# Optimization experiments

Measured on AMD Instinct MI355X. Metric: run time of the kernel, lower is better.

## Reference

```python
"""One inference step (DEPTH layers) of a hybrid chunk-causal streaming encoder.

Each layer: sandwich RMSNorm around a parallel-head-group token mixer and a ConvFFN.
The mixer applies ONE combined input projection whose columns are split among three head groups:
  A) forgetting attention (FoX), 8 heads x 64: per-frame causal softmax attention with a
     cumulative log-forget bias, no other positional encoding;
  B) chunked spatial-gating MLP (gMLP SGU), 4 channel groups x 64: u * (W_s v + b) over
     128-position chunks, W_s masked block-lower-triangular at CHUNK=64 granularity;
  C) memory cross-attention, 4 heads x 64, into 256 memory tokens.
Group outputs are RMS-normalised per group, concatenated and mixed by ONE output projection.
Channel mixer: gated MLP with a causal depthwise convolution (width 3) on the activated branch.

Inputs: x_prompt (BATCH, SEQ, D_MODEL), x_sample (DEC_BATCH, DEC_SEQ, D_MODEL),
  mem_prompt (BATCH, 256, D_MODEL),
  cache_fox_k / cache_fox_v (DEPTH, DEC_BATCH, PAST_LEN, 8, 64), cache_fox_logf (DEPTH, DEC_BATCH, PAST_LEN, 8),
  cache_mem_k / cache_mem_v (DEPTH, DEC_BATCH, 256, 4, 64), cache_ffn_conv (DEPTH, DEC_BATCH, 2, FFN_DIM),
  then per-layer weights stacked on a leading DEPTH axis.
Output tuple:
  y_prompt (BATCH, SEQ, D_MODEL), y_sample (DEC_BATCH, DEC_SEQ, D_MODEL),
  new_fox_k_prompt, new_fox_v_prompt (DEPTH, BATCH, SEQ, 8, 64), new_fox_logf_prompt (DEPTH, BATCH, SEQ, 8),
  new_mem_k_prompt, new_mem_v_prompt (DEPTH, BATCH, 256, 4, 64), new_ffn_conv_prompt (DEPTH, BATCH, 2, FFN_DIM),
  new_fox_k_sample, new_fox_v_sample (DEPTH, DEC_BATCH, DEC_SEQ, 8, 64), new_fox_logf_sample (DEPTH, DEC_BATCH, DEC_SEQ, 8),
  new_gmlp_v_sample (DEPTH, DEC_BATCH, DEC_SEQ, 256), new_ffn_conv_sample (DEPTH, DEC_BATCH, 2, FFN_DIM).
"""
import jax, jax.numpy as jnp
from jax import lax

D_MODEL = 1024
BATCH = 8
SEQ = 2048
DEPTH = 2
DEC_BATCH = 16
DEC_SEQ = 16
PAST_LEN = 1024

CHUNK = 64
MIX_WIDTH = D_MODEL
HEAD_DIM = 64
FOX_WIDTH = MIX_WIDTH // 2
FOX_HEADS = FOX_WIDTH // HEAD_DIM
SGU_WIDTH = MIX_WIDTH // 4
SGU_GROUPS = 4
SGU_GROUP_DIM = SGU_WIDTH // SGU_GROUPS
GMLP_CHUNK = 128
MEM_WIDTH = MIX_WIDTH // 4
MEM_HEADS = 4
MEM_HEAD_DIM = MEM_WIDTH // MEM_HEADS
N_MEM = 256
FFN_DIM = 2816
CONV_WIDTH = 3
Q_BLOCK = 128
RMS_EPS = 1e-6
NEG_INF = -1e30
IN_COLS = 3 * FOX_WIDTH + FOX_HEADS + 2 * SGU_WIDTH + MEM_WIDTH
SPLITS = (FOX_WIDTH, 2 * FOX_WIDTH, 3 * FOX_WIDTH, 3 * FOX_WIDTH + FOX_HEADS,
          3 * FOX_WIDTH + FOX_HEADS + 2 * SGU_WIDTH)


def rmsnorm(x, g):
    xf = x.astype(jnp.float32)
    y = xf * lax.rsqrt(jnp.mean(xf * xf, axis=-1, keepdims=True) + RMS_EPS)
    return (y * g.astype(jnp.float32)).astype(x.dtype)


def fox_attend(q, k, v, c_q, c_k, pos_q, pos_k):
    s = jnp.einsum('bqhd,bkhd->bhqk', q, k, preferred_element_type=jnp.float32) * (HEAD_DIM ** -0.5)
    s = s + jnp.swapaxes(c_q, 1, 2)[:, :, :, None] - jnp.swapaxes(c_k, 1, 2)[:, :, None, :]
    mask = pos_k[None, :] <= pos_q[:, None]
    s = jnp.where(mask[None, None], s, NEG_INF)
    p = jax.nn.softmax(s, axis=-1)
    return jnp.einsum('bhqk,bkhd->bqhd', p.astype(v.dtype), v)


def fox_prompt(q, k, v, c):
    B, S, H, Dh = q.shape
    nb = S // Q_BLOCK
    pos = jnp.arange(S)
    qb = q.reshape(B, nb, Q_BLOCK, H, Dh).transpose(1, 0, 2, 3, 4)
    cb = c.reshape(B, nb, Q_BLOCK, H).transpose(1, 0, 2, 3)
    pb = pos.reshape(nb, Q_BLOCK)
    out = lax.map(lambda blk: fox_attend(blk[0], k, v, blk[1], c, blk[2], pos), (qb, cb, pb))
    return out.transpose(1, 0, 2, 3, 4).reshape(B, S, H * Dh)


def spatial_gating(gm, w_s, b_s, g_sgu, L):
    z = jax.nn.gelu(gm)
    u, vv = jnp.split(z, 2, axis=-1)
    vv = rmsnorm(vv, g_sgu)
    B, T, _ = vv.shape
    idx = jnp.arange(GMLP_CHUNK)
    mask = (idx[None, :] // CHUNK) <= (idx[:, None] // CHUNK)
    w = jnp.where(mask[None], w_s, 0.0)[:, :L, :L]
    vc = vv.reshape(B, T // L, L, SGU_GROUPS, SGU_GROUP_DIM)
    mixed = jnp.einsum('gij,bcjgd->bcigd', w, vc) + b_s[:, :L].T[None, None, :, :, None]
    return u * mixed.reshape(B, T, SGU_WIDTH), vv


def memory_kv(mem, g_mem, w_mem_kv):
    B, N, _ = mem.shape
    kv = rmsnorm(mem, g_mem) @ w_mem_kv
    mk, mv = jnp.split(kv, 2, axis=-1)
    return (mk.reshape(B, N, MEM_HEADS, MEM_HEAD_DIM), mv.reshape(B, N, MEM_HEADS, MEM_HEAD_DIM))


def memory_attend(q, k, v):
    s = jnp.einsum('bqhd,bkhd->bhqk', q, k, preferred_element_type=jnp.float32) * (MEM_HEAD_DIM ** -0.5)
    p = jax.nn.softmax(s, axis=-1)
    return jnp.einsum('bhqk,bkhd->bqhd', p.astype(v.dtype), v)


def causal_dwconv(a_ext, w, b):
    T = a_ext.shape[1] - (CONV_WIDTH - 1)
    out = b + w[0] * a_ext[:, 0:T]
    for i in range(1, CONV_WIDTH):
        out = out + w[i] * a_ext[:, i:i + T]
    return out


def trunk_layer(x, mem_k, mem_v, hist, p):
    (g_pre_mix, w_in, b_forget, w_s, b_s, g_sgu, g_group_out, w_out, g_post_mix,
     g_pre_ffn, w_up, w_dw, b_dw, w_down, g_post_ffn) = p
    B, T, _ = x.shape
    h = rmsnorm(x, g_pre_mix)
    q, k, v, fg, gm, qm = jnp.split(h @ w_in, SPLITS, axis=-1)
    q = q.reshape(B, T, FOX_HEADS, HEAD_DIM)
    k = k.reshape(B, T, FOX_HEADS, HEAD_DIM)
    v = v.reshape(B, T, FOX_HEADS, HEAD_DIM)
    logf = jax.nn.log_sigmoid((fg + b_forget).astype(jnp.float32))
    if hist is None:
        c = jnp.cumsum(logf, axis=1)
        fox = fox_prompt(q, k, v, c)
        L = GMLP_CHUNK
        a_hist = jnp.zeros((B, CONV_WIDTH - 1, FFN_DIM), x.dtype)
    else:
        hk, hv, hlogf, a_hist = hist
        P = hk.shape[1]
        c = jnp.cumsum(jnp.concatenate([hlogf.astype(jnp.float32), logf], axis=1), axis=1)
        fox = fox_attend(q, jnp.concatenate([hk, k], axis=1), jnp.concatenate([hv, v], axis=1),
                         c[:, P:], c, P + jnp.arange(T), jnp.arange(P + T)).reshape(B, T, FOX_WIDTH)
        L = T
    sgu, v_rows = spatial_gating(gm, w_s, b_s, g_sgu, L)
    mem = memory_attend(qm.reshape(B, T, MEM_HEADS, MEM_HEAD_DIM), mem_k, mem_v).reshape(B, T, MEM_WIDTH)
    mixed = jnp.concatenate([
        rmsnorm(fox, g_group_out[:FOX_WIDTH]),
        rmsnorm(sgu, g_group_out[FOX_WIDTH:FOX_WIDTH + SGU_WIDTH]),
        rmsnorm(mem, g_group_out[FOX_WIDTH + SGU_WIDTH:])], axis=-1)
    x = x + rmsnorm(mixed @ w_out, g_post_mix)
    h2 = rmsnorm(x, g_pre_ffn)
    a, lin = jnp.split(h2 @ w_up, 2, axis=-1)
    a_ext = jnp.concatenate([a_hist.astype(a.dtype), a], axis=1)
    ffn = (jax.nn.silu(causal_dwconv(a_ext, w_dw, b_dw)) * lin) @ w_down
    x = x + rmsnorm(ffn, g_post_ffn)
    return x, (k, v, logf.astype(x.dtype), v_rows, a_ext[:, -(CONV_WIDTH - 1):])


def setup_inputs(seed: int = 0) -> dict:
    key = jax.random.key(seed)
    ks = jax.random.split(key, 32)
    nrm = lambda i, shape, s=1.0: s * jax.random.normal(ks[i], shape, jnp.float32)
    gain = lambda i, shape: 1.0 + 0.1 * jax.random.normal(ks[i], shape, jnp.float32)
    return {
        'x_prompt': nrm(0, (BATCH, SEQ, D_MODEL)),
        'x_sample': nrm(1, (DEC_BATCH, DEC_SEQ, D_MODEL)),
        'mem_prompt': nrm(2, (BATCH, N_MEM, D_MODEL)),
        'cache_fox_k': nrm(3, (DEPTH, DEC_BATCH, PAST_LEN, FOX_HEADS, HEAD_DIM)),
        'cache_fox_v': nrm(4, (DEPTH, DEC_BATCH, PAST_LEN, FOX_HEADS, HEAD_DIM)),
        'cache_fox_logf': jax.nn.log_sigmoid(3.0 + nrm(5, (DEPTH, DEC_BATCH, PAST_LEN, FOX_HEADS))),
        'cache_mem_k': nrm(6, (DEPTH, DEC_BATCH, N_MEM, MEM_HEADS, MEM_HEAD_DIM)),
        'cache_mem_v': nrm(7, (DEPTH, DEC_BATCH, N_MEM, MEM_HEADS, MEM_HEAD_DIM)),
        'cache_ffn_conv': nrm(8, (DEPTH, DEC_BATCH, CONV_WIDTH - 1, FFN_DIM)),
        'g_pre_mix': gain(9, (DEPTH, D_MODEL)),
        'w_in': nrm(10, (DEPTH, D_MODEL, IN_COLS), D_MODEL ** -0.5),
        'b_forget': 3.0 + nrm(11, (DEPTH, FOX_HEADS), 0.5),
        'w_spatial': nrm(12, (DEPTH, SGU_GROUPS, GMLP_CHUNK, GMLP_CHUNK), 0.5 * GMLP_CHUNK ** -0.5),
        'b_spatial': gain(13, (DEPTH, SGU_GROUPS, GMLP_CHUNK)),
        'g_sgu': gain(14, (DEPTH, SGU_WIDTH)),
        'g_mem': gain(15, (DEPTH, D_MODEL)),
        'w_mem_kv': nrm(16, (DEPTH, D_MODEL, 2 * MEM_WIDTH), D_MODEL ** -0.5),
        'g_group_out': gain(17, (DEPTH, MIX_WIDTH)),
        'w_out': nrm(18, (DEPTH, MIX_WIDTH, D_MODEL), MIX_WIDTH ** -0.5),
        'g_post_mix': gain(19, (DEPTH, D_MODEL)),
        'g_pre_ffn': gain(20, (DEPTH, D_MODEL)),
        'w_up': nrm(21, (DEPTH, D_MODEL, 2 * FFN_DIM), D_MODEL ** -0.5),
        'w_dwconv': nrm(22, (DEPTH, CONV_WIDTH, FFN_DIM), CONV_WIDTH ** -0.5),
        'b_dwconv': nrm(23, (DEPTH, FFN_DIM), 0.02),
        'w_down': nrm(24, (DEPTH, FFN_DIM, D_MODEL), FFN_DIM ** -0.5),
        'g_post_ffn': gain(25, (DEPTH, D_MODEL)),
    }


def reference(x_prompt, x_sample, mem_prompt, cache_fox_k, cache_fox_v, cache_fox_logf,
              cache_mem_k, cache_mem_v, cache_ffn_conv, g_pre_mix, w_in, b_forget, w_spatial,
              b_spatial, g_sgu, g_mem, w_mem_kv, g_group_out, w_out, g_post_mix, g_pre_ffn,
              w_up, w_dwconv, b_dwconv, w_down, g_post_ffn):
    yp, ys = x_prompt, x_sample
    pk_l, pv_l, plf_l, pmk_l, pmv_l, pconv_l = [], [], [], [], [], []
    sk_l, sv_l, slf_l, sgv_l, sconv_l = [], [], [], [], []
    for l in range(DEPTH):
        p = (g_pre_mix[l], w_in[l], b_forget[l], w_spatial[l], b_spatial[l], g_sgu[l],
             g_group_out[l], w_out[l], g_post_mix[l], g_pre_ffn[l], w_up[l], w_dwconv[l],
             b_dwconv[l], w_down[l], g_post_ffn[l])
        mk, mv = memory_kv(mem_prompt, g_mem[l], w_mem_kv[l])
        yp, (pk, pv, plf, _, pconv) = trunk_layer(yp, mk, mv, None, p)
        ys, (sk, sv, slf, sgv, sconv) = trunk_layer(
            ys, cache_mem_k[l], cache_mem_v[l],
            (cache_fox_k[l], cache_fox_v[l], cache_fox_logf[l], cache_ffn_conv[l]), p)
        pk_l.append(pk); pv_l.append(pv); plf_l.append(plf)
        pmk_l.append(mk); pmv_l.append(mv); pconv_l.append(pconv)
        sk_l.append(sk); sv_l.append(sv); slf_l.append(slf); sgv_l.append(sgv); sconv_l.append(sconv)
    return (yp, ys,
            jnp.stack(pk_l), jnp.stack(pv_l), jnp.stack(plf_l),
            jnp.stack(pmk_l), jnp.stack(pmv_l), jnp.stack(pconv_l),
            jnp.stack(sk_l), jnp.stack(sv_l), jnp.stack(slf_l),
            jnp.stack(sgv_l), jnp.stack(sconv_l))
```

## Files before the change

### kernel.hip

```cpp
#include <hip/hip_runtime.h>
#include <hip/hip_cooperative_groups.h>
#include <cstdio>
#include <cstdint>
namespace cg = cooperative_groups;
#define LAS __attribute__((address_space(3)))
typedef unsigned short us;
typedef float f32x16 __attribute__((ext_vector_type(16)));
typedef short s16x4 __attribute__((ext_vector_type(4)));

constexpr int DM = 1024, NTP = 16384, NTS = 256, NT = NTP + NTS, SEQ = 2048, NBP = 8, NBS = 16, PAST = 1024;
constexpr int INC = 2312, NIN = 2304, FF = 2816, NUP = 5632, NMEMROWS = 2048;
constexpr float LOG2E = 1.4426950408889634f, C2 = 0.125f * 1.4426950408889634f, EPS = 1e-6f;

constexpr size_t O_Y = 0, O_YS = 16777216, O_PK = 17039360, O_PV = 33816576, O_PLF = 50593792, O_PMK = 50855936, O_PMV = 51904512,
                 O_PCONV = 52953088, O_SK = 53043200, O_SV = 53305344, O_SLF = 53567488, O_SGV = 53571584, O_SCONV = 53702656, O_END = 53882880;
constexpr size_t MiB = 1u << 20;
constexpr size_t WS_WIN = 0;
constexpr size_t WS_WOUT = 10 * MiB;
constexpr size_t WS_WUP = 14 * MiB;
constexpr size_t WS_WDOWN = 36 * MiB;
constexpr size_t WS_WMEM = 47 * MiB;
constexpr size_t WS_XB = 49 * MiB;
constexpr size_t WS_MEMB = 82 * MiB;
constexpr size_t WS_MKV = 86 * MiB;
// ... 34 lines not shown
#define PG8_LAS __attribute__((address_space(3)))
typedef unsigned short bf16_t;
typedef short bf16x8 __attribute__((ext_vector_type(8)));
typedef float f32x4 __attribute__((ext_vector_type(4)));
typedef unsigned u32x4 __attribute__((ext_vector_type(4)));
constexpr int BM = 256, BK = 64, HALF = 128, HTB = HALF * BK * 2  , STAGE_BYTES = 8 * HTB, NXCD = 8, WGM = 8;

__host__ __device__ __forceinline__ int lds_byte(int r, int c) { const int st = (r >> 4) * 2 + (c >> 5), rr = r & 15, cc = c & 31, ob = rr * 64 + cc * 2; return st * 1024 + (ob ^ (((ob >> 9) & 1) << 5)); }
__host__ __device__ __forceinline__ void stage_rc(int b, int& R, int& C) { const int st = b / 1024, sb = b % 1024, swz = sb ^ (((sb >> 9) & 1) << 5); R = (st >> 1) * 16 + swz / 64; C = (st & 1) * 32 + (swz % 64) / 2; }
__host__ __device__ __forceinline__ int perm32(int rho) { const int n = rho >> 4, i = rho & 15; return 8 * (i >> 2) + 4 * n + (i & 3); }

struct Unit { int pm, pn; };
struct Gemm { const bf16_t* A; const bf16_t* Bt; int M, N, K; };

struct StaticOrder {
    int nM, nN, nwg, G, c;
    __host__ __device__ void init(int M, int N, int G_, int c_) { nM = M / BM; nN = N / BM; nwg = nM * nN; G = G_; c = c_; }
    __host__ __device__ bool next(int i, Unit& u) const {
        const long L = (long)i * G + c; if (L >= nwg) return false;
        int wgid = (int)L; { const int q = nwg / NXCD, r = nwg % NXCD, xcd = wgid % NXCD, off = wgid / NXCD; wgid = (xcd < r ? xcd * (q + 1) : r * (q + 1) + (xcd - r) * q) + off; }
        const int nig = WGM * nN, gid = wgid / nig, fm = gid * WGM, gsz = (nM - fm) < WGM ? (nM - fm) : WGM;
        u.pm = fm + ((wgid % nig) % gsz); u.pn = (wgid % nig) / gsz; return true;
    }
    __device__ __forceinline__ void a_ready(const Unit&) const {}
    __device__ __forceinline__ void done(const Unit&) const {}
};
__device__ __forceinline__ unsigned cvt_pk_bf16(float lo, float hi) { unsigned r; asm volatile("v_cvt_pk_bf16_f32 %0, %1, %2" : "=v"(r) : "v"(lo), "v"(hi)); return r; }
struct EpiIn {
    static constexpr bool PERM = true, AFTER_DRAIN = false;
    int mode, l; unsigned char* ws; float* out;
    __device__ __forceinline__ void operator()(const f32x4 (&acc)[2][2][4][2], const Unit& u, int wr, int wc, int fr_, int fq_) const {
        int fr = fr_, fq = fq_; asm volatile("" : "+v"(fr), "+v"(fq));
        const int pn = u.pn;
        const float* rs = (const float*)(ws + (mode == 0 ? WS_RS : WS_RSMEM));
        bf16_t* const QB = (bf16_t*)(ws + WS_QB); bf16_t* const KB = (bf16_t*)(ws + WS_KB); bf16_t* const VB = (bf16_t*)(ws + WS_VB); bf16_t* const UB = (bf16_t*)(ws + WS_UB);
        bf16_t* const ZB = (bf16_t*)(ws + WS_ZB); bf16_t* const QMB = (bf16_t*)(ws + WS_QMB); bf16_t* const MKV = (bf16_t*)(ws + WS_MKV) + (size_t)l * NMEMROWS * 512;
        float* const oKp = out + O_PK + (size_t)l * NTP * 512; float* const oVp = out + O_PV + (size_t)l * NTP * 512; float* const oKs = out + O_SK + (size_t)l * NTS * 512; float* const oVs = out + O_SV + (size_t)l * NTS * 512;
        float* const oMK = out + O_PMK + (size_t)l * NMEMROWS * 256; float* const oMV = out + O_PMV + (size_t)l * NMEMROWS * 256;
        bf16_t* bdst; int bp; int bc; float mult = 1.f; int act = 0; float* fP = nullptr; float* fS = nullptr; int fp_ = 0, fc = 0;
        if (mode == 0) {
            if (pn < 2) { bdst = QB; bp = 512; bc = pn * 256; mult = C2; }
            else if (pn < 4) { bdst = KB; bp = 512; bc = (pn - 2) * 256; fP = oKp; fS = oKs; fp_ = 512; fc = bc; }
            else if (pn < 6) { bdst = VB; bp = 512; bc = (pn - 4) * 256; fP = oVp; fS = oVs; fp_ = 512; fc = bc; }
            else if (pn == 6) { bdst = UB; bp = 256; bc = 0; act = 1; }
            else if (pn == 7) { bdst = ZB; bp = 256; bc = 0; act = 1; }
            else { bdst = QMB; bp = 256; bc = 0; mult = C2; }
        } else { bdst = MKV; bp = 512; bc = pn * 256; fP = pn ? oMV : oMK; fS = fP; fp_ = 256; fc = 0; }
#pragma unroll
        for (int ai = 0; ai < 2; ++ai)
#pragma unroll
            for (int m = 0; m < 4; ++m) {
                const int row = u.pm * BM + ai * HALF + wr * 64 + m * 16 + fr;
                const float s = rs[row] * mult;
                float* frow = nullptr;
                if (fP) frow = (mode == 0 && row >= NTP) ? fS + (size_t)(row - NTP) * fp_ + fc : fP + (size_t)row * fp_ + fc;
#pragma unroll
                for (int bj = 0; bj < 2; ++bj) {
                    const int lc = bj * HALF + wc * 32 + 8 * fq;
                    f32x4 v0 = acc[ai][bj][m][0] * s, v1 = acc[ai][bj][m][1] * s;
                    if (act) { v0 = (f32x4){gelu_tanh(v0[0]), gelu_tanh(v0[1]), gelu_tanh(v0[2]), gelu_tanh(v0[3])}; v1 = (f32x4){gelu_tanh(v1[0]), gelu_tanh(v1[1]), gelu_tanh(v1[2]), gelu_tanh(v1[3])}; }
                    if (frow) { *(f32x4*)(frow + lc) = v0; *(f32x4*)(frow + lc + 4) = v1; }
                    u32x4 w; w.x = cvt_pk_bf16(v0[0], v0[1]); w.y = cvt_pk_bf16(v0[2], v0[3]); w.z = cvt_pk_bf16(v1[0], v1[1]); w.w = cvt_pk_bf16(v1[2], v1[3]);
                    *(u32x4*)(bdst + (size_t)row * bp + bc + lc) = w;
                }
            }
    }
};
struct EpiY {
    static constexpr bool PERM = true, AFTER_DRAIN = false;
    unsigned char* ws;
    __device__ __forceinline__ void operator()(const f32x4 (&acc)[2][2][4][2], const Unit& u, int wr, int wc, int fr_, int fq_) const {
        int fr = fr_, fq = fq_; asm volatile("" : "+v"(fr), "+v"(fq));
        bf16_t* const Y = (bf16_t*)(ws + WS_Y); float* const YSQ = (float*)(ws + WS_YSQ);
#pragma unroll
        for (int ai = 0; ai < 2; ++ai)
#pragma unroll
            for (int m = 0; m < 4; ++m) {
                const int row = u.pm * BM + ai * HALF + wr * 64 + m * 16 + fr;
                float ss = 0.f;
#pragma unroll
                for (int bj = 0; bj < 2; ++bj) {
                    const int c = u.pn * BM + bj * HALF + wc * 32 + 8 * fq;
                    const f32x4 v0 = acc[ai][bj][m][0], v1 = acc[ai][bj][m][1];
                    u32x4 w; w.x = cvt_pk_bf16(v0[0], v0[1]); w.y = cvt_pk_bf16(v0[2], v0[3]); w.z = cvt_pk_bf16(v1[0], v1[1]); w.w = cvt_pk_bf16(v1[2], v1[3]);
                    *(u32x4*)(Y + (size_t)row * DM + c) = w;
                    ss += (v0[0] * v0[0] + v0[1] * v0[1]) + (v0[2] * v0[2] + v0[3] * v0[3]) + (v1[0] * v1[0] + v1[1] * v1[1]) + (v1[2] * v1[2] + v1[3] * v1[3]);
                }
                ss += __shfl_xor(ss, 16); ss += __shfl_xor(ss, 32);
                if (fq == 0) YSQ[(size_t)row * 16 + u.pn * 4 + wc] = ss;
            }
    }
};
struct EpiUp {
    static constexpr bool PERM = true, AFTER_DRAIN = false;
    unsigned char* ws; const float* wdw; const float* bdw;
    __device__ __forceinline__ void operator()(const f32x4 (&acc)[2][2][4][2], const Unit& u, int wr, int wc, int fr_, int fq_) const {
        int fr = fr_, fq = fq_; asm volatile("" : "+v"(fr), "+v"(fq));
        const int f0 = u.pn * 128 + wc * 32 + 8 * fq;
        const float* rs = (const float*)(ws + WS_RS); bf16_t* const G = (bf16_t*)(ws + WS_G);
        float* const AF = (float*)(ws + WS_AF); float* const LF = (float*)(ws + WS_LF); float* const AL = (float*)(ws + WS_AL); float* const SA = (float*)(ws + WS_SA); float* const SL = (float*)(ws + WS_SL);
        const int lane = fq * 16 + fr;
        if (u.pm == NTP / BM) {
#pragma unroll
            for (int ai = 0; ai < 2; ++ai)
#pragma unroll
                for (int m = 0; m < 4; ++m) {
                    const int lr = ai * HALF + wr * 64 + m * 16 + fr; const float s = rs[NTP + lr];
                    *(f32x4*)(SA + (size_t)lr * FF + f0) = acc[ai][0][m][0] * s; *(f32x4*)(SA + (size_t)lr * FF + f0 + 4) = acc[ai][0][m][1] * s;
                    *(f32x4*)(SL + (size_t)lr * FF + f0) = acc[ai][1][m][0] * s; *(f32x4*)(SL + (size_t)lr * FF + f0 + 4) = acc[ai][1][m][1] * s;
                }
            return;
        }
        const int src1 = (lane & 48) | ((fr - 1) & 15), src2 = (lane & 48) | ((fr - 2) & 15);
#pragma unroll
        for (int n = 0; n < 2; ++n) {
            const int fn = f0 + 4 * n;
            const f32x4 w0 = *(const f32x4*)(wdw + fn), w1 = *(const f32x4*)(wdw + FF + fn), w2 = *(const f32x4*)(wdw + 2 * FF + fn), bb = *(const f32x4*)(bdw + fn);
#pragma unroll
            for (int ai = 0; ai < 2; ++ai) {
                const int strip = u.pm * 4 + ai * 2 + wr;
                f32x4 ap = {0.f, 0.f, 0.f, 0.f};
#pragma unroll
                for (int m = 0; m < 4; ++m) {
                    const int row = u.pm * BM + ai * HALF + wr * 64 + m * 16 + fr; const float s = rs[row];
                    const f32x4 a = acc[ai][0][m][n] * s, li = acc[ai][1][m][n] * s; f32x4 gv;
#pragma unroll
                    for (int e = 0; e < 4; ++e) {
                        const float s1 = (fr == 15) ? ap[e] : a[e], s2 = (fr >= 14) ? ap[e] : a[e];
                        const float a1 = __shfl(s1, src1), a0 = __shfl(s2, src2);
                        gv[e] = silu_f(bb[e] + w0[e] * a0 + w1[e] * a1 + w2[e] * a[e]) * li[e];
                    }
                    if (m == 0 && fr < 2) {
                        *(f32x4*)(AF + ((size_t)strip * 2 + fr) * FF + fn) = a; *(f32x4*)(LF + ((size_t)strip * 2 + fr) * FF + fn) = li;
                    } else {
                        unsigned long long w = (unsigned long long)cvt_pk_bf16(gv[0], gv[1]) | ((unsigned long long)cvt_pk_bf16(gv[2], gv[3]) << 32);
                        *(unsigned long long*)(G + (size_t)row * FF + fn) = w;
                    }
                    if (m == 3 && fr >= 14) *(f32x4*)(AL + ((size_t)strip * 2 + (fr - 14)) * FF + fn) = a;
                    ap = a;
                    __builtin_amdgcn_sched_barrier(0);
                }
            }
        }
    }
};
template <class Epi, class Sched, bool ALIGN_EPI = false, bool SP2 = false>
__device__ __forceinline__ void gemm_phase(PG8_LAS unsigned char* lds, const Gemm g, const Sched& S, const Epi& E) {
    const int tid = otid(), wid = __builtin_amdgcn_readfirstlane(tid >> 6), lane = tid & 63, wr = wid >> 2, wc = wid & 3, fr = lane & 15, fq = lane >> 4;
    const int K = g.K, nt = K / BK;
    unsigned voffA[2], voffB[2];
#pragma unroll
    for (int i = 0; i < 2; ++i) { int R, C; stage_rc(tid * 16 + i * 8192, R, C); const int Rb = Epi::PERM ? ((R & ~31) + perm32(R & 31)) : R;
        voffA[i] = (unsigned)(R * K + C) * 2u; voffB[i] = (unsigned)(Rb * K + C) * 2u; }
    const size_t kstep = (size_t)(BK * 2);
    const size_t hstep = (size_t)HALF * K * 2;
    const size_t tstep = 2 * hstep;
    const unsigned ldsw = (unsigned)wid * 1024u;
    const int aoff = lds_byte(wr * 64 + fr, fq * 8), boff = lds_byte(wc * 32 + fr, fq * 8);
// ... 144 lines not shown
                                         us* XB, float* RS, const float* win_l, const float* gpre, const float* bfg, float* lfP, float* lfS, LAS float* wfg) {
    const int tid_ = otid(), lane = tid_ & 63, wid = tid_ >> 6;
    if (DO_FG) {
        __syncthreads();
#pragma unroll
        for (int i = 0; i < 2; ++i) { const int k = tid_ + 512 * i; const float g = gpre[k];
            const f32x4 wa = *(const f32x4*)(win_l + (size_t)k * INC + 1536), wb = *(const f32x4*)(win_l + (size_t)k * INC + 1540);
            wfg[0 * 1028 + k] = g * wa[0]; wfg[1 * 1028 + k] = g * wa[1]; wfg[2 * 1028 + k] = g * wa[2]; wfg[3 * 1028 + k] = g * wa[3];
            wfg[4 * 1028 + k] = g * wb[0]; wfg[5 * 1028 + k] = g * wb[1]; wfg[6 * 1028 + k] = g * wb[2]; wfg[7 * 1028 + k] = g * wb[3]; }
        __syncthreads();
    }
    for (int row = blockIdx.x * 8 + wid; row < nrows; row += gridDim.x * 8) {
        const float* xr = (row < NTP) ? xP + (size_t)row * DM : xS + (size_t)(row - NTP) * DM;
        f32x4 v[4];
#pragma unroll
        for (int j = 0; j < 4; ++j) v[j] = *(const f32x4*)(xr + 4 * lane + 256 * j);
        if (HAS_Y) {
            const f32x4* q = (const f32x4*)(YSQ + (size_t)row * 16); const f32x4 a = q[0], b = q[1], c = q[2], d = q[3];
            const float ss = ((a[0] + a[1]) + (a[2] + a[3])) + ((b[0] + b[1]) + (b[2] + b[3])) + ((c[0] + c[1]) + (c[2] + c[3])) + ((d[0] + d[1]) + (d[2] + d[3]));
            const float ry = rsqrtf(ss * (1.f / DM) + EPS);
#pragma unroll
            for (int j = 0; j < 4; ++j) { const unsigned long long yw = *(const unsigned long long*)(Y + (size_t)row * DM + 4 * lane + 256 * j);
                const f32x4 y = {bf2f((unsigned)yw & 0xffffu), bf2f(((unsigned)yw) >> 16), bf2f((unsigned)(yw >> 32) & 0xffffu), bf2f((unsigned)(yw >> 48))}; const f32x4 g = *(const f32x4*)(gpost + 4 * lane + 256 * j); v[j] = v[j] + y * ry * g; }
        }
        if (xdst) {
#pragma unroll
            for (int j = 0; j < 4; ++j) *(f32x4*)(xdst + (size_t)row * DM + 4 * lane + 256 * j) = v[j];
        }
        if (WRITE_B) {
            float s = 0.f;
#pragma unroll
            for (int j = 0; j < 4; ++j) s += (v[j][0] * v[j][0] + v[j][1] * v[j][1]) + (v[j][2] * v[j][2] + v[j][3] * v[j][3]);
            const float rs = rsqrtf(wave_sum(s) * (1.f / DM) + EPS);
            if (lane == 0) RS[row] = rs;
#pragma unroll
            for (int j = 0; j < 4; ++j) { unsigned long long o = (unsigned long long)pk2(v[j][0], v[j][1]) | ((unsigned long long)pk2(v[j][2], v[j][3]) << 32); *(unsigned long long*)(XB + (size_t)row * DM + 4 * lane + 256 * j) = o; }
            if (DO_FG) {
                float f[8];
#pragma unroll
                for (int h = 0; h < 8; ++h) { f[h] = 0.f;
#pragma unroll
                    for (int j = 0; j < 4; ++j) { const f32x4 w = *(LAS const f32x4*)(wfg + h * 1028 + 4 * lane + 256 * j); f[h] += (v[j][0] * w[0] + v[j][1] * w[1]) + (v[j][2] * w[2] + v[j][3] * w[3]); } }
#pragma unroll
                for (int h = 0; h < 8; ++h) f[h] = wave_sum(f[h]);
                if (lane < 8) {
                    float z = 0.f;
#pragma unroll
                    for (int h = 0; h < 8; ++h) if (lane == h) z = f[h];
                    z = z * rs + bfg[lane];
                    const float lf = fminf(z, 0.f) - log1pf(__expf(-fabsf(z)));
                    if (row < NTP) lfP[(size_t)row * 8 + lane] = lf; else lfS[(size_t)(row - NTP) * 8 + lane] = lf;
                }
            }
        }
    }
}

constexpr int KPB = 144, VPB = 192, FL_V0 = 64 * KPB, FL_BUF = 64 * KPB + 64 * VPB, FL_BIAS = 2 * FL_BUF, FL_MISC = FL_BIAS + 2048 * 4;
__device__ __forceinline__ void flash_unit(LAS unsigned char* lds, const us* Q, int qp, const us* K, int kp, const us* V, int vp, us* O, int op, int ntiles, int band, bool use_bias) {
    const int tid = otid(), lane = tid & 63, wid = tid >> 6, r32 = lane & 31, hi = lane >> 5;
    bf16x8 qf[4];
#pragma unroll
    for (int d0 = 0; d0 < 4; ++d0) qf[d0] = *(const bf16x8*)(Q + (size_t)(wid * 32 + r32) * qp + d0 * 16 + hi * 8);
    const int srow = tid >> 3, sch = tid & 7;
    const us* kg = K + (size_t)srow * kp + sch * 8; const us* vg = V + (size_t)srow * vp + sch * 8;
    u32x4 kreg = *(const u32x4*)kg, vreg = *(const u32x4*)vg;
    *(LAS u32x4*)(lds + srow * KPB + sch * 16) = kreg; *(LAS u32x4*)(lds + FL_V0 + srow * VPB + sch * 16) = vreg;
    __syncthreads();
    f32x16 o0 = {}, o1 = {}; float mrun = -1e30f, lrun = 0.f;
// ... 275 lines not shown
    }
    for (int v = vcu; v < 256; v += G) { const int bh = v >> 3, qb = v & 7, b = bh >> 2, h = bh & 3; const us* mkv = A_MKV + (size_t)b * 256 * 512 + h * 64;
        flash_unit(lds, A_QMB + ((size_t)b * SEQ + qb * 256) * 256 + h * 64, 256, mkv, 512, mkv + 256, 512,
                   A_CAT + ((size_t)b * SEQ + qb * 256) * DM + 768 + h * 64, DM, 4, 0, false); }
    for (int v = G - 1 - vcu; v < 128; v += G) sgu_unit(lds, v * 128, A_ZB, A_UB, A_CAT, A_WS, A_BS, A_GS);
    for (int v = vcu; v < 128; v += G) { const int b = v >> 3, h = v & 7; const size_t co = ((size_t)(l * NBS + b) * PAST) * 512 + h * 64, no = ((size_t)l * NTS + 16 * b) * 512 + h * 64;
        small_attn(lds, A_QB + (size_t)(NTP + 16 * b) * 512 + h * 64, 512, INP(3) + co, INP(4) + co, 512, PAST, OUTB + O_SK + no, OUTB + O_SV + no, 512, 16,
                   INP(5) + ((size_t)(l * NBS + b) * PAST) * 8 + h, OUTB + O_SLF + (size_t)l * NTS * 8 + (size_t)(16 * b) * 8 + h, true, A_CAT + (size_t)(NTP + 16 * b) * DM + h * 64, DM); }
    for (int v = G - 1 - vcu; v < 64; v += G) { const int b = v >> 2, h = v & 3; const size_t co = ((size_t)(l * NBS + b) * 256) * 256 + h * 64;
        small_attn(lds, A_QMB + (size_t)(NTP + 16 * b) * 256 + h * 64, 256, INP(6) + co, INP(7) + co, 256, 256,
                   nullptr, nullptr, 0, 0, nullptr, nullptr, false, A_CAT + (size_t)(NTP + 16 * b) * DM + 768 + h * 64, DM); }
    for (int v = vcu - 128; v >= 0 && v < 16; v += G) sgu_sample_unit(lds, v, A_ZB, A_UB, A_CAT, A_WS, A_BS, A_GS, OUTB + O_SGV + (size_t)l * NTS * 256);
}
__device__ __forceinline__ void gnorm_phase(const P& p, int l) {
    const int tid_ = otid(), lane = tid_ & 63, wid = tid_ >> 6; us* CAT = (us*)(WSB + WS_CAT); const float* gg = INP(17) + (size_t)l * DM;
    for (int row = blockIdx.x * 8 + wid; row < NT; row += gridDim.x * 8) {
        u32x4* rp = (u32x4*)(CAT + (size_t)row * DM + 16 * lane); const u32x4 w0 = rp[0], w1 = rp[1];
        float v[16];
#pragma unroll
        for (int e = 0; e < 4; ++e) { v[2 * e] = bf2f(w0[e] & 0xffffu); v[2 * e + 1] = bf2f(w0[e] >> 16); v[8 + 2 * e] = bf2f(w1[e] & 0xffffu); v[8 + 2 * e + 1] = bf2f(w1[e] >> 16); }
        float ss = 0.f;
#pragma unroll
        for (int e = 0; e < 16; ++e) ss += v[e] * v[e];
        ss += __shfl_xor(ss, 1); ss += __shfl_xor(ss, 2); ss += __shfl_xor(ss, 4); ss += __shfl_xor(ss, 8);
        const float s16 = __shfl_xor(ss, 16); float wdt = 256.f; if (lane < 32) { ss += s16; wdt = 512.f; }
        const float r = rsqrtf(ss / wdt + EPS);
        const f32x4 g0 = *(const f32x4*)(gg + 16 * lane), g1 = *(const f32x4*)(gg + 16 * lane + 4), g2 = *(const f32x4*)(gg + 16 * lane + 8), g3 = *(const f32x4*)(gg + 16 * lane + 12);
        u32x4 o0, o1;
        o0.x = pk2(v[0] * r * g0[0], v[1] * r * g0[1]); o0.y = pk2(v[2] * r * g0[2], v[3] * r * g0[3]); o0.z = pk2(v[4] * r * g1[0], v[5] * r * g1[1]); o0.w = pk2(v[6] * r * g1[2], v[7] * r * g1[3]);
        o1.x = pk2(v[8] * r * g2[0], v[9] * r * g2[1]); o1.y = pk2(v[10] * r * g2[2], v[11] * r * g2[3]); o1.z = pk2(v[12] * r * g3[0], v[13] * r * g3[1]); o1.w = pk2(v[14] * r * g3[2], v[15] * r * g3[3]);
        rp[0] = o0; rp[1] = o1;
    }
}
__device__ __forceinline__ void fixup_phase(const P& p, int l) {
    const float* wdw = INP(22) + (size_t)l * 3 * FF; const float* bdw = INP(23) + (size_t)l * FF;
    const float* AF = (const float*)(WSB + WS_AF); const float* LF = (const float*)(WSB + WS_LF); const float* AL = (const float*)(WSB + WS_AL);
    const float* SA = (const float*)(WSB + WS_SA); const float* SL = (const float*)(WSB + WS_SL); us* G = (us*)(WSB + WS_G);
    const int gt = blockIdx.x * 512 + otid(), gn = gridDim.x * 512;
    for (int i = gt; i < 256 * 2 * FF; i += gn) { const int f = i % FF, sr = i / FF, rr = sr & 1, s = sr >> 1;
        const bool first = (s & 31) == 0;
        const float l0 = first ? 0.f : AL[((size_t)(s - 1) * 2) * FF + f], l1 = first ? 0.f : AL[((size_t)(s - 1) * 2 + 1) * FF + f];
        const float a2 = AF[(size_t)sr * FF + f], a1 = rr ? AF[((size_t)s * 2) * FF + f] : l1, a0 = rr ? l1 : l0;
        const float g = silu_f(bdw[f] + wdw[f] * a0 + wdw[FF + f] * a1 + wdw[2 * FF + f] * a2) * LF[(size_t)sr * FF + f];
        G[((size_t)s * 64 + rr) * FF + f] = (us)f2bf(g); }
    const float* hist = INP(8) + (size_t)l * NBS * 2 * FF;
    for (int i = gt; i < NTS * FF; i += gn) { const int f = i % FF, r = i / FF, b = r >> 4, t = r & 15;
        const float a2 = SA[(size_t)r * FF + f];
        const float a1 = (t >= 1) ? SA[(size_t)(r - 1) * FF + f] : hist[((size_t)b * 2 + 1) * FF + f];
        const float a0 = (t >= 2) ? SA[(size_t)(r - 2) * FF + f] : hist[((size_t)b * 2 + t) * FF + f];
        const float g = silu_f(bdw[f] + wdw[f] * a0 + wdw[FF + f] * a1 + wdw[2 * FF + f] * a2) * SL[(size_t)r * FF + f];
        G[((size_t)NTP + r) * FF + f] = (us)f2bf(g); }
    float* oc = OUTB + O_PCONV + (size_t)l * NBP * 2 * FF;
    for (int i = gt; i < NBP * 2 * FF; i += gn) { const int f = i % FF, br = i / FF, b = br >> 1, rr = br & 1; oc[i] = AL[((size_t)(32 * b + 31) * 2 + rr) * FF + f]; }
    float* os = OUTB + O_SCONV + (size_t)l * NBS * 2 * FF;
    for (int i = gt; i < NBS * 2 * FF; i += gn) { const int f = i % FF, br = i / FF, b = br >> 1, rr = br & 1; os[i] = SA[((size_t)b * 16 + 14 + rr) * FF + f]; }
}
__device__ __forceinline__ void small_gemm(LAS unsigned char* lds, const us* A  , const us* Bt, int K, us* Y, float* YSQ) {
    const int tid = otid(), lane = tid & 63, wid = tid >> 6, cg4 = wid & 3, kh = wid >> 2, rl = lane & 15, kq = lane >> 4;
    LAS float* xch = (LAS float*)lds;
    for (int it = blockIdx.x; it < 256; it += gridDim.x) {
        const int rb = it >> 4, cb = it & 15;
        const us* ap = A + (size_t)(rb * 16 + rl) * K + kh * (K / 2) + 8 * kq; const us* bp = Bt + (size_t)(cb * 64 + cg4 * 16 + rl) * K + kh * (K / 2) + 8 * kq;
        f32x4 acc = {0.f, 0.f, 0.f, 0.f};
#pragma unroll 8
        for (int k = 0; k < K / 2; k += 32) acc = MFMA16(*(const bf16x8*)(ap + k), *(const bf16x8*)(bp + k), acc);
        if (kh == 1) *(LAS f32x4*)(xch + (cg4 * 64 + lane) * 4) = acc;
        __syncthreads();
        if (kh == 0) {
            acc = acc + *(LAS const f32x4*)(xch + (cg4 * 64 + lane) * 4);
            const int col = cb * 64 + cg4 * 16 + rl;
#pragma unroll
            for (int r = 0; r < 4; ++r) { const int row = rb * 16 + 4 * kq + r; Y[(size_t)row * DM + col] = (us)f2bf(acc[r]);
                float ss = acc[r] * acc[r]; ss += __shfl_xor(ss, 1); ss += __shfl_xor(ss, 2); ss += __shfl_xor(ss, 4); ss += __shfl_xor(ss, 8);
                if (rl == 0) xch[1024 + cg4 * 16 + 4 * kq + r] = ss; }
        }
        __syncthreads();
        if (tid < 16) YSQ[(size_t)(rb * 16 + tid) * 16 + cb] = (xch[1024 + tid] + xch[1024 + 16 + tid]) + (xch[1024 + 32 + tid] + xch[1024 + 48 + tid]);
        __syncthreads();
    }
}
constexpr int LDS_BYTES = 147456;
constexpr int NPHASE = 19;
#define XB_TMO      128
#define XB_XCNT(j)  (256  + 64 * (j))
#define XB_XSUB(j)  (1280 + 64 * (j))
#define XB_XGEN(j)  (2304 + 64 * (j))
#define XB_TOP      3328
#define XB_TOPGEN   3392
#define XCD_BAR_WORDS 3456
#define XB_SPIN_CAP (1u << 18)

__device__ __forceinline__ unsigned xb_ld(unsigned* p)              { return __hip_atomic_load(p, __ATOMIC_RELAXED, __HIP_MEMORY_SCOPE_AGENT); }
__device__ __forceinline__ unsigned xb_add(unsigned* p, unsigned v) { return __hip_atomic_fetch_add(p, v, __ATOMIC_RELAXED, __HIP_MEMORY_SCOPE_AGENT); }
__device__ __forceinline__ unsigned xb_xcc_id() { return (unsigned)__builtin_amdgcn_s_getreg((3 << 11) | 20) & 0xFu; }
#define XB_SPIN(cond, bar) do { unsigned _sp = 0; while (cond) { __builtin_amdgcn_s_sleep(1); \
    if ((++_sp & 255u) == 0u) { if (xb_ld(&(bar)[XB_TMO])) break; if (_sp > XB_SPIN_CAP) { atomicAdd(&(bar)[XB_TMO], 1u); break; } } } } while (0)

struct XcdBarrier {
    unsigned* bar; unsigned x;
    volatile LAS unsigned* st;
};

__device__ __forceinline__ XcdBarrier xcd_barrier_post(unsigned* bar, volatile LAS unsigned* st) {
    XcdBarrier b; b.bar = bar; b.x = xb_xcc_id(); b.st = st;
    if (threadIdx.x == 0) (void)xb_add(&bar[XB_XCNT(b.x)], 1u);
    return b;
}
__device__ __forceinline__ void xcd_barrier_complete(unsigned* bar, unsigned x, unsigned& nloc, unsigned& nx) {
    const unsigned G = gridDim.x * gridDim.y * gridDim.z;
    unsigned sum, cnt, mine, sp = 0u;
    for (;;) {
        sum = 0u; cnt = 0u; mine = 0u;
#pragma unroll
        for (unsigned j = 0; j < 16; ++j) { const unsigned c = xb_ld(&bar[XB_XCNT(j)]); sum += c; cnt += (c > 0u) ? 1u : 0u; mine = (j == x) ? c : mine; }
        if (sum == G) break;
// ... 18 lines not shown
            asm volatile("s_waitcnt vmcnt(0)" ::: "memory");
            const unsigned og = xb_add(&bar[XB_TOP], 1u);
            const unsigned tg = og / nx;
            if (og + 1u == (tg + 1u) * nx) xb_add(&bar[XB_TOPGEN], 1u);
            else XB_SPIN(xb_ld(&bar[XB_TOPGEN]) == tg, bar);
            __builtin_amdgcn_fence(__ATOMIC_ACQUIRE, "agent");
            xb_add(&bar[XB_XGEN(b.x)], 1u);
            asm volatile("s_waitcnt vmcnt(0)" ::: "memory");
        } else {
            XB_SPIN(xb_ld(&bar[XB_XGEN(b.x)]) == gen, bar);
            __builtin_amdgcn_fence(__ATOMIC_ACQUIRE, "agent");
            asm volatile("s_waitcnt vmcnt(0)" ::: "memory");
        }
    }
    __syncthreads();
}


__global__ void __launch_bounds__(512, 2) mega(P p) {
    extern __shared__ __attribute__((aligned(16))) unsigned char lds_raw[];
    LAS unsigned char* lds = (LAS unsigned char*)lds_raw;
    volatile LAS unsigned* xst = (volatile LAS unsigned*)(lds + LDS_BYTES - 16);
    if (threadIdx.x < 4) xst[threadIdx.x] = 0u;
    __syncthreads();
    if (p.coop) { cg::grid_group grid = cg::this_grid(); grid.sync();
        (void)xcd_barrier_post((unsigned*)(WSB + WS_CTL), xst); }
#define XB ((us*)(WSB + WS_XB))
#define RS ((float*)(WSB + WS_RS))
#define X (OUTB + O_Y)
#define Y ((us*)(WSB + WS_Y))
#define YSQ ((float*)(WSB + WS_YSQ))
    for (int ph = p.ph_lo; ph < p.ph_hi; ++ph) {
#ifdef RPT_MASK
      for (int rep = 0; rep < ((ph > 0 && ((RPT_MASK >> ((ph - 1) % 9)) & 1)) || (ph == 0 && (RPT_MASK & 0x200)) ? 2 : 1); ++rep) {
#else
      {
#endif
        if (ph == 0) {
            prep_phase(p, lds);
            row_pass<false, true, true>(INP(0), INP(1), NT, nullptr, nullptr, nullptr, nullptr, XB, RS, INP(10), INP(9), INP(11), OUTB + O_PLF, OUTB + O_SLF, (LAS float*)lds);
            row_pass<false, false, true>(INP(2), INP(2), NMEMROWS, nullptr, nullptr, nullptr, nullptr, (us*)(WSB + WS_MEMB), (float*)(WSB + WS_RSMEM), nullptr, nullptr, nullptr, nullptr, nullptr, (LAS float*)lds);
        } else {
            const int l = (ph - 1) / 9, s = (ph - 1) % 9;
            if (s == 0) {
                { pg8::Gemm g{XB, (const us*)(WSB + WS_WIN) + (size_t)l * NIN * DM, NT, NIN, DM}; pg8::StaticOrder S; S.init(NT, NIN, gridDim.x, blockIdx.x);
                  pg8::EpiIn E{0, l, WSB, OUTB};
                  pg8::gemm_phase<pg8::EpiIn, pg8::StaticOrder, true, true>(lds, g, S, E); }
                if (l == 0) {
#pragma unroll 1
                    for (int ll = 0; ll < 2; ++ll) {
                        pg8::Gemm g{(const us*)(WSB + WS_MEMB), (const us*)(WSB + WS_WMEM) + (size_t)ll * 512 * DM, NMEMROWS, 512, DM}; pg8::StaticOrder S; S.init(NMEMROWS, 512, gridDim.x, (blockIdx.x + 80 + 16 * ll) % gridDim.x);
                        pg8::EpiIn E{1, ll, WSB, OUTB};
                        pg8::gemm_phase<pg8::EpiIn, pg8::StaticOrder, true, true>(lds, g, S, E); }
                }
            } else if (s == 1) { attn_phase(p, lds, l);
            } else if (s == 2) { gnorm_phase(p, l);
            } else if (s == 3 || s == 7) {
                const us* A = (s == 3) ? (const us*)(WSB + WS_CAT) : (const us*)(WSB + WS_G); const int K = (s == 3) ? DM : FF;
                const us* Bt = (s == 3) ? (const us*)(WSB + WS_WOUT) + (size_t)l * DM * DM : (const us*)(WSB + WS_WDOWN) + (size_t)l * DM * FF;
                { pg8::Gemm g{A, Bt, NTP, DM, K}; pg8::StaticOrder S; S.init(NTP, DM, gridDim.x, blockIdx.x); pg8::EpiY E{WSB};
                  pg8::gemm_phase<pg8::EpiY, pg8::StaticOrder, true, true>(lds, g, S, E); }
                small_gemm(lds, A + (size_t)NTP * K, Bt, K, Y + (size_t)NTP * DM, YSQ + (size_t)NTP * 16);
            } else if (s == 4) {
                const float* xp = (l == 0) ? INP(0) : X; const float* xs = (l == 0) ? INP(1) : X + (size_t)NTP * DM;
                row_pass<true, false, true>(xp, xs, NT, X, Y, YSQ, INP(19) + (size_t)l * DM, XB, RS, nullptr, nullptr, nullptr, nullptr, nullptr, (LAS float*)lds);
            } else if (s == 5) {
                pg8::Gemm g{XB, (const us*)(WSB + WS_WUP) + (size_t)l * NUP * DM, NT, NUP, DM}; pg8::StaticOrder S; S.init(NT, NUP, gridDim.x, blockIdx.x);
                pg8::EpiUp E{WSB, INP(22) + (size_t)l * 3 * FF, INP(23) + (size_t)l * FF};
                pg8::gemm_phase<pg8::EpiUp, pg8::StaticOrder, true, true>(lds, g, S, E);
            } else if (s == 6) { fixup_phase(p, l);
            } else {
                if (l == 0) row_pass<true, true, true>(X, X + (size_t)NTP * DM, NT, X, Y, YSQ, INP(25), XB, RS, INP(10) + (size_t)DM * INC, INP(9) + DM, INP(11) + 8, OUTB + O_PLF + (size_t)NTP * 8, OUTB + O_SLF + (size_t)NTS * 8, (LAS float*)lds);
                else row_pass<true, false, false>(X, X + (size_t)NTP * DM, NT, X, Y, YSQ, INP(25) + DM, nullptr, nullptr, nullptr, nullptr, nullptr, nullptr, nullptr, (LAS float*)lds);
            }
        }
      }
        if (p.coop && ph + 1 < p.ph_hi) { XcdBarrier xb_; xb_.bar = (unsigned*)(WSB + WS_CTL); xb_.x = xb_xcc_id(); xb_.st = xst; xcd_barrier(xb_); }
    }
}

#undef XB
#undef RS
#undef X
#undef Y
#undef YSQ
extern "C" void kernel_launch(void* const* d_in, const int* in_sizes, int n_in, void* d_out, int out_size, void* d_ws, size_t ws_size, hipStream_t stream) {
    static int grid = 0;
    if (grid == 0) {
        if (n_in != 26 || out_size != (int)O_END || ws_size < WS_END) { fprintf(stderr, "kernel_launch: unexpected sizes n_in %d out %d ws %zu (need %zu)\n", n_in, out_size, ws_size, (size_t)WS_END); grid = -1; return; }
        int dev = 0, cus = 0, per_cu = 0;
        (void)hipGetDevice(&dev); (void)hipDeviceGetAttribute(&cus, hipDeviceAttributeMultiprocessorCount, dev);
        if (hipFuncSetAttribute((const void*)mega, hipFuncAttributeMaxDynamicSharedMemorySize, LDS_BYTES) != hipSuccess) { fprintf(stderr, "kernel_launch: hipFuncSetAttribute failed\n"); grid = -1; return; }
        (void)hipOccupancyMaxActiveBlocksPerMultiprocessor(&per_cu, (const void*)mega, 512, LDS_BYTES);
        (void)hipGetLastError();
        if (per_cu < 1) fprintf(stderr, "kernel_launch: occupancy query says %d blocks per CU\n", per_cu);
        grid = cus > 0 ? cus : 256;
    }
    if (grid < 0) return;
    if (hipMemsetAsync((char*)d_ws + WS_CTL, 0, 16384, stream) != hipSuccess) { fprintf(stderr, "kernel_launch: memset failed\n"); return; }
    P p{};
    for (int i = 0; i < 26; ++i) p.in[i] = (const float*)d_in[i];
    p.out = (float*)d_out; p.ws = (unsigned char*)d_ws; p.pad = 0;
#ifndef MK_MULTI
// ... 9 lines not shown
```

Measured before the change: 1.675 ms.

## Fold RMS scale into normalized activations and fuse conv fixup into neighbouring phases

The row pass now multiplies activations by the RMS reciprocal before writing the bf16 copy, so the GEMM epilogues no longer read and apply a per-row scale. The sample-stream depthwise convolution is computed directly in the up-projection epilogue using lane shuffles plus the cached history, and it also writes the sample conv state there. The remaining prompt chunk-boundary fixup is done per panel at the start of the down-projection phase. Together these remove one grid-wide barrier phase and the extra passes over SA/SL. The trade-off is a small rounding change from scaling before the bf16 conversion, and some serial fixup work ahead of the down GEMM.

```diff
diff --git a/kernel.hip b/kernel.hip
--- a/kernel.hip
+++ b/kernel.hip
@@ -90,7 +90,6 @@
     __device__ __forceinline__ void operator()(const f32x4 (&acc)[2][2][4][2], const Unit& u, int wr, int wc, int fr_, int fq_) const {
         int fr = fr_, fq = fq_; asm volatile("" : "+v"(fr), "+v"(fq));
         const int pn = u.pn;
-        const float* rs = (const float*)(ws + (mode == 0 ? WS_RS : WS_RSMEM));
         bf16_t* const QB = (bf16_t*)(ws + WS_QB); bf16_t* const KB = (bf16_t*)(ws + WS_KB); bf16_t* const VB = (bf16_t*)(ws + WS_VB); bf16_t* const UB = (bf16_t*)(ws + WS_UB);
         bf16_t* const ZB = (bf16_t*)(ws + WS_ZB); bf16_t* const QMB = (bf16_t*)(ws + WS_QMB); bf16_t* const MKV = (bf16_t*)(ws + WS_MKV) + (size_t)l * NMEMROWS * 512;
         float* const oKp = out + O_PK + (size_t)l * NTP * 512; float* const oVp = out + O_PV + (size_t)l * NTP * 512; float* const oKs = out + O_SK + (size_t)l * NTS * 512; float* const oVs = out + O_SV + (size_t)l * NTS * 512;
@@ -109,7 +108,7 @@
 #pragma unroll
             for (int m = 0; m < 4; ++m) {
                 const int row = u.pm * BM + ai * HALF + wr * 64 + m * 16 + fr;
-                const float s = rs[row] * mult;
+                const float s = mult;
                 float* frow = nullptr;
                 if (fP) frow = (mode == 0 && row >= NTP) ? fS + (size_t)(row - NTP) * fp_ + fc : fP + (size_t)row * fp_ + fc;
 #pragma unroll
@@ -151,25 +150,40 @@
 };
 struct EpiUp {
     static constexpr bool PERM = true, AFTER_DRAIN = false;
-    unsigned char* ws; const float* wdw; const float* bdw;
+    unsigned char* ws; const float* wdw; const float* bdw; const float* hist; float* osc;
     __device__ __forceinline__ void operator()(const f32x4 (&acc)[2][2][4][2], const Unit& u, int wr, int wc, int fr_, int fq_) const {
         int fr = fr_, fq = fq_; asm volatile("" : "+v"(fr), "+v"(fq));
         const int f0 = u.pn * 128 + wc * 32 + 8 * fq;
-        const float* rs = (const float*)(ws + WS_RS); bf16_t* const G = (bf16_t*)(ws + WS_G);
-        float* const AF = (float*)(ws + WS_AF); float* const LF = (float*)(ws + WS_LF); float* const AL = (float*)(ws + WS_AL); float* const SA = (float*)(ws + WS_SA); float* const SL = (float*)(ws + WS_SL);
+        bf16_t* const G = (bf16_t*)(ws + WS_G);
+        float* const AF = (float*)(ws + WS_AF); float* const LF = (float*)(ws + WS_LF); float* const AL = (float*)(ws + WS_AL);
         const int lane = fq * 16 + fr;
+        const int src1 = (lane & 48) | ((fr - 1) & 15), src2 = (lane & 48) | ((fr - 2) & 15);
         if (u.pm == NTP / BM) {
 #pragma unroll
-            for (int ai = 0; ai < 2; ++ai)
-#pragma unroll
-                for (int m = 0; m < 4; ++m) {
-                    const int lr = ai * HALF + wr * 64 + m * 16 + fr; const float s = rs[NTP + lr];
-                    *(f32x4*)(SA + (size_t)lr * FF + f0) = acc[ai][0][m][0] * s; *(f32x4*)(SA + (size_t)lr * FF + f0 + 4) = acc[ai][0][m][1] * s;
-                    *(f32x4*)(SL + (size_t)lr * FF + f0) = acc[ai][1][m][0] * s; *(f32x4*)(SL + (size_t)lr * FF + f0 + 4) = acc[ai][1][m][1] * s;
-                }
+            for (int n = 0; n < 2; ++n) {
+                const int fn = f0 + 4 * n;
+                const f32x4 w0 = *(const f32x4*)(wdw + fn), w1 = *(const f32x4*)(wdw + FF + fn), w2 = *(const f32x4*)(wdw + 2 * FF + fn), bb = *(const f32x4*)(bdw + fn);
+#pragma unroll
+                for (int ai = 0; ai < 2; ++ai)
+#pragma unroll
+                    for (int m = 0; m < 4; ++m) {
+                        const int b = 8 * ai + 4 * wr + m, row = NTP + 16 * b + fr;
+                        const f32x4 a = acc[ai][0][m][n], li = acc[ai][1][m][n]; f32x4 gv, h0 = {0.f, 0.f, 0.f, 0.f}, h1 = {0.f, 0.f, 0.f, 0.f};
+                        if (fr < 2) { h0 = *(const f32x4*)(hist + ((size_t)b * 2) * FF + fn); h1 = *(const f32x4*)(hist + ((size_t)b * 2 + 1) * FF + fn); }
+#pragma unroll
+                        for (int e = 0; e < 4; ++e) {
+                            const float p1 = __shfl(a[e], src1), p2 = __shfl(a[e], src2);
+                            const float a1 = (fr == 0) ? h1[e] : p1, a0 = (fr == 0) ? h0[e] : ((fr == 1) ? h1[e] : p2);
+                            gv[e] = silu_f(bb[e] + w0[e] * a0 + w1[e] * a1 + w2[e] * a[e]) * li[e];
+                        }
+                        unsigned long long w = (unsigned long long)cvt_pk_bf16(gv[0], gv[1]) | ((unsigned long long)cvt_pk_bf16(gv[2], gv[3]) << 32);
+                        *(unsigned long long*)(G + (size_t)row * FF + fn) = w;
+                        if (fr >= 14) *(f32x4*)(osc + ((size_t)b * 2 + (fr - 14)) * FF + fn) = a;
+                        __builtin_amdgcn_sched_barrier(0);
+                    }
+            }
             return;
         }
-        const int src1 = (lane & 48) | ((fr - 1) & 15), src2 = (lane & 48) | ((fr - 2) & 15);
 #pragma unroll
         for (int n = 0; n < 2; ++n) {
             const int fn = f0 + 4 * n;
@@ -180,8 +194,8 @@
                 f32x4 ap = {0.f, 0.f, 0.f, 0.f};
 #pragma unroll
                 for (int m = 0; m < 4; ++m) {
-                    const int row = u.pm * BM + ai * HALF + wr * 64 + m * 16 + fr; const float s = rs[row];
-                    const f32x4 a = acc[ai][0][m][n] * s, li = acc[ai][1][m][n] * s; f32x4 gv;
+                    const int row = u.pm * BM + ai * HALF + wr * 64 + m * 16 + fr;
+                    const f32x4 a = acc[ai][0][m][n], li = acc[ai][1][m][n]; f32x4 gv;
 #pragma unroll
                     for (int e = 0; e < 4; ++e) {
                         const float s1 = (fr == 15) ? ap[e] : a[e], s2 = (fr >= 14) ? ap[e] : a[e];
@@ -392,9 +406,8 @@
 #pragma unroll
             for (int j = 0; j < 4; ++j) s += (v[j][0] * v[j][0] + v[j][1] * v[j][1]) + (v[j][2] * v[j][2] + v[j][3] * v[j][3]);
             const float rs = rsqrtf(wave_sum(s) * (1.f / DM) + EPS);
-            if (lane == 0) RS[row] = rs;
-#pragma unroll
-            for (int j = 0; j < 4; ++j) { unsigned long long o = (unsigned long long)pk2(v[j][0], v[j][1]) | ((unsigned long long)pk2(v[j][2], v[j][3]) << 32); *(unsigned long long*)(XB + (size_t)row * DM + 4 * lane + 256 * j) = o; }
+#pragma unroll
+            for (int j = 0; j < 4; ++j) { unsigned long long o = (unsigned long long)pk2(v[j][0] * rs, v[j][1] * rs) | ((unsigned long long)pk2(v[j][2] * rs, v[j][3] * rs) << 32); *(unsigned long long*)(XB + (size_t)row * DM + 4 * lane + 256 * j) = o; }
             if (DO_FG) {
                 float f[8];
 #pragma unroll
@@ -736,28 +749,25 @@
         rp[0] = o0; rp[1] = o1;
     }
 }
-__device__ __forceinline__ void fixup_phase(const P& p, int l) {
+__device__ __forceinline__ void fix_panel(const P& p, int l, int pm) {
     const float* wdw = INP(22) + (size_t)l * 3 * FF; const float* bdw = INP(23) + (size_t)l * FF;
-    const float* AF = (const float*)(WSB + WS_AF); const float* LF = (const float*)(WSB + WS_LF); const float* AL = (const float*)(WSB + WS_AL);
-    const float* SA = (const float*)(WSB + WS_SA); const float* SL = (const float*)(WSB + WS_SL); us* G = (us*)(WSB + WS_G);
+    const float* AF = (const float*)(WSB + WS_AF); const float* LF = (const float*)(WSB + WS_LF); const float* AL = (const float*)(WSB + WS_AL); us* G = (us*)(WSB + WS_G);
+#pragma unroll 2
+    for (int i = otid(); i < 8 * (FF / 4); i += 512) { const int f = (i % (FF / 4)) * 4, q = i / (FF / 4), rr = q & 1, s = 4 * pm + (q >> 1), sr = 2 * s + rr;
+        const bool first = (s & 31) == 0; const f32x4 z = {0.f, 0.f, 0.f, 0.f};
+        const f32x4 l0 = first ? z : *(const f32x4*)(AL + ((size_t)(s - 1) * 2) * FF + f), l1 = first ? z : *(const f32x4*)(AL + ((size_t)(s - 1) * 2 + 1) * FF + f);
+        const f32x4 a2 = *(const f32x4*)(AF + (size_t)sr * FF + f), a1 = rr ? *(const f32x4*)(AF + ((size_t)s * 2) * FF + f) : l1, a0 = rr ? l1 : l0;
+        const f32x4 w0 = *(const f32x4*)(wdw + f), w1 = *(const f32x4*)(wdw + FF + f), w2 = *(const f32x4*)(wdw + 2 * FF + f), bb = *(const f32x4*)(bdw + f), li = *(const f32x4*)(LF + (size_t)sr * FF + f);
+        f32x4 g;
+#pragma unroll
+        for (int e = 0; e < 4; ++e) g[e] = silu_f(bb[e] + w0[e] * a0[e] + w1[e] * a1[e] + w2[e] * a2[e]) * li[e];
+        *(unsigned long long*)(G + ((size_t)s * 64 + rr) * FF + f) = (unsigned long long)pk2(g[0], g[1]) | ((unsigned long long)pk2(g[2], g[3]) << 32); }
+}
+__device__ __forceinline__ void conv_state_out(const P& p, int l) {
+    const float* AL = (const float*)(WSB + WS_AL);
     const int gt = blockIdx.x * 512 + otid(), gn = gridDim.x * 512;
-    for (int i = gt; i < 256 * 2 * FF; i += gn) { const int f = i % FF, sr = i / FF, rr = sr & 1, s = sr >> 1;
-        const bool first = (s & 31) == 0;
-        const float l0 = first ? 0.f : AL[((size_t)(s - 1) * 2) * FF + f], l1 = first ? 0.f : AL[((size_t)(s - 1) * 2 + 1) * FF + f];
-        const float a2 = AF[(size_t)sr * FF + f], a1 = rr ? AF[((size_t)s * 2) * FF + f] : l1, a0 = rr ? l1 : l0;
-        const float g = silu_f(bdw[f] + wdw[f] * a0 + wdw[FF + f] * a1 + wdw[2 * FF + f] * a2) * LF[(size_t)sr * FF + f];
-        G[((size_t)s * 64 + rr) * FF + f] = (us)f2bf(g); }
-    const float* hist = INP(8) + (size_t)l * NBS * 2 * FF;
-    for (int i = gt; i < NTS * FF; i += gn) { const int f = i % FF, r = i / FF, b = r >> 4, t = r & 15;
-        const float a2 = SA[(size_t)r * FF + f];
-        const float a1 = (t >= 1) ? SA[(size_t)(r - 1) * FF + f] : hist[((size_t)b * 2 + 1) * FF + f];
-        const float a0 = (t >= 2) ? SA[(size_t)(r - 2) * FF + f] : hist[((size_t)b * 2 + t) * FF + f];
-        const float g = silu_f(bdw[f] + wdw[f] * a0 + wdw[FF + f] * a1 + wdw[2 * FF + f] * a2) * SL[(size_t)r * FF + f];
-        G[((size_t)NTP + r) * FF + f] = (us)f2bf(g); }
     float* oc = OUTB + O_PCONV + (size_t)l * NBP * 2 * FF;
     for (int i = gt; i < NBP * 2 * FF; i += gn) { const int f = i % FF, br = i / FF, b = br >> 1, rr = br & 1; oc[i] = AL[((size_t)(32 * b + 31) * 2 + rr) * FF + f]; }
-    float* os = OUTB + O_SCONV + (size_t)l * NBS * 2 * FF;
-    for (int i = gt; i < NBS * 2 * FF; i += gn) { const int f = i % FF, br = i / FF, b = br >> 1, rr = br & 1; os[i] = SA[((size_t)b * 16 + 14 + rr) * FF + f]; }
 }
 __device__ __forceinline__ void small_gemm(LAS unsigned char* lds, const us* A  , const us* Bt, int K, us* Y, float* YSQ) {
     const int tid = otid(), lane = tid & 63, wid = tid >> 6, cg4 = wid & 3, kh = wid >> 2, rl = lane & 15, kq = lane >> 4;
@@ -784,7 +794,7 @@
     }
 }
 constexpr int LDS_BYTES = 147456;
-constexpr int NPHASE = 19;
+constexpr int NPHASE = 17;
 #define XB_TMO      128
 #define XB_XCNT(j)  (256  + 64 * (j))
 #define XB_XSUB(j)  (1280 + 64 * (j))
@@ -869,7 +879,7 @@
 #define YSQ ((float*)(WSB + WS_YSQ))
     for (int ph = p.ph_lo; ph < p.ph_hi; ++ph) {
 #ifdef RPT_MASK
-      for (int rep = 0; rep < ((ph > 0 && ((RPT_MASK >> ((ph - 1) % 9)) & 1)) || (ph == 0 && (RPT_MASK & 0x200)) ? 2 : 1); ++rep) {
+      for (int rep = 0; rep < ((ph > 0 && ((RPT_MASK >> ((ph - 1) % 8)) & 1)) || (ph == 0 && (RPT_MASK & 0x200)) ? 2 : 1); ++rep) {
 #else
       {
 #endif
@@ -878,7 +888,7 @@
             row_pass<false, true, true>(INP(0), INP(1), NT, nullptr, nullptr, nullptr, nullptr, XB, RS, INP(10), INP(9), INP(11), OUTB + O_PLF, OUTB + O_SLF, (LAS float*)lds);
             row_pass<false, false, true>(INP(2), INP(2), NMEMROWS, nullptr, nullptr, nullptr, nullptr, (us*)(WSB + WS_MEMB), (float*)(WSB + WS_RSMEM), nullptr, nullptr, nullptr, nullptr, nullptr, (LAS float*)lds);
         } else {
-            const int l = (ph - 1) / 9, s = (ph - 1) % 9;
+            const int l = (ph - 1) / 8, s = (ph - 1) % 8;
             if (s == 0) {
                 { pg8::Gemm g{XB, (const us*)(WSB + WS_WIN) + (size_t)l * NIN * DM, NT, NIN, DM}; pg8::StaticOrder S; S.init(NT, NIN, gridDim.x, blockIdx.x);
                   pg8::EpiIn E{0, l, WSB, OUTB};
@@ -892,10 +902,13 @@
                 }
             } else if (s == 1) { attn_phase(p, lds, l);
             } else if (s == 2) { gnorm_phase(p, l);
-            } else if (s == 3 || s == 7) {
+            } else if (s == 3 || s == 6) {
                 const us* A = (s == 3) ? (const us*)(WSB + WS_CAT) : (const us*)(WSB + WS_G); const int K = (s == 3) ? DM : FF;
                 const us* Bt = (s == 3) ? (const us*)(WSB + WS_WOUT) + (size_t)l * DM * DM : (const us*)(WSB + WS_WDOWN) + (size_t)l * DM * FF;
                 { pg8::Gemm g{A, Bt, NTP, DM, K}; pg8::StaticOrder S; S.init(NTP, DM, gridDim.x, blockIdx.x); pg8::EpiY E{WSB};
+                  if (s == 6) { pg8::Unit uu; int lastpm = -1;
+                      for (int i = 0; S.next(i, uu); ++i) if (uu.pm != lastpm) { fix_panel(p, l, uu.pm); lastpm = uu.pm; }
+                      conv_state_out(p, l); __syncthreads(); }
                   pg8::gemm_phase<pg8::EpiY, pg8::StaticOrder, true, true>(lds, g, S, E); }
                 small_gemm(lds, A + (size_t)NTP * K, Bt, K, Y + (size_t)NTP * DM, YSQ + (size_t)NTP * 16);
             } else if (s == 4) {
@@ -903,9 +916,8 @@
                 row_pass<true, false, true>(xp, xs, NT, X, Y, YSQ, INP(19) + (size_t)l * DM, XB, RS, nullptr, nullptr, nullptr, nullptr, nullptr, (LAS float*)lds);
             } else if (s == 5) {
                 pg8::Gemm g{XB, (const us*)(WSB + WS_WUP) + (size_t)l * NUP * DM, NT, NUP, DM}; pg8::StaticOrder S; S.init(NT, NUP, gridDim.x, blockIdx.x);
-                pg8::EpiUp E{WSB, INP(22) + (size_t)l * 3 * FF, INP(23) + (size_t)l * FF};
+                pg8::EpiUp E{WSB, INP(22) + (size_t)l * 3 * FF, INP(23) + (size_t)l * FF, INP(8) + (size_t)l * NBS * 2 * FF, OUTB + O_SCONV + (size_t)l * NBS * 2 * FF};
                 pg8::gemm_phase<pg8::EpiUp, pg8::StaticOrder, true, true>(lds, g, S, E);
-            } else if (s == 6) { fixup_phase(p, l);
             } else {
                 if (l == 0) row_pass<true, true, true>(X, X + (size_t)NTP * DM, NT, X, Y, YSQ, INP(25), XB, RS, INP(10) + (size_t)DM * INC, INP(9) + DM, INP(11) + 8, OUTB + O_PLF + (size_t)NTP * 8, OUTB + O_SLF + (size_t)NTS * 8, (LAS float*)lds);
                 else row_pass<true, false, false>(X, X + (size_t)NTP * DM, NT, X, Y, YSQ, INP(25) + DM, nullptr, nullptr, nullptr, nullptr, nullptr, nullptr, nullptr, (LAS float*)lds);
```

Measured after the change: 1.648 ms. About the same (-1.6%).
